# Performance work log

Hardware: AMD Instinct MI355X
Metric: run time of the kernel (lower is better)

## Reference

```python
"""Hybrid diffusion / flow-matching backbone layer over latent tokens with a context prefix.

Each trunk layer has two pre-norm residual sub-layers, both adaLN-modulated (shift, scale, gate
from SiLU(cond) through a per-layer linear map):
  1. parallel token mixers on one combined input projection:
       - bidirectional HGRN2 gated linear recurrence (state expansion, per-layer forget lower bound,
         chunkwise form); each latent scan starts from its direction's final context state
       - FNet Fourier mixing: real part of the 2-D DFT over (positions, group channels), 4 groups
     each branch projected to D_MODEL, merged by per-channel sigmoid gates, then one output projection
  2. PEER product-key retrieval of single-neuron experts.
Context tokens use the same weights, are modulated by c_ctx and only read context tokens.
A final RMSNorm is applied to the latent stream.

Inputs : x (BATCH, SEQ, D_MODEL), c (BATCH, D_MODEL), ctx (BATCH, CTX_LEN, D_MODEL), c_ctx (D_MODEL,)
         plus per-layer parameters (see setup_inputs).
Output : latent stream (BATCH, SEQ, D_MODEL).
"""
import jax, jax.numpy as jnp
from jax import lax

D_MODEL = 1024
BATCH = 8
SEQ = 4096
DEPTH = 1

CTX_LEN = 256
EPS = 1e-6
HG_HEADS = 4
HG_DK = 128
HG_DV = 128
HG_WIDTH = HG_HEADS * HG_DK
CHUNK = 64
FT_GROUPS = 4
FT_GROUP_W = 128
FT_WIDTH = FT_GROUPS * FT_GROUP_W
IN_COLS = 5 * HG_WIDTH + FT_WIDTH + 2 * D_MODEL
SPLIT_POINTS = (HG_WIDTH, 2 * HG_WIDTH, 3 * HG_WIDTH, 4 * HG_WIDTH, 5 * HG_WIDTH,
                5 * HG_WIDTH + FT_WIDTH, 5 * HG_WIDTH + FT_WIDTH + D_MODEL)
PEER_HEADS = 8
PEER_NKEYS = 128
PEER_EXPERTS = PEER_NKEYS * PEER_NKEYS
PEER_DKEY = 256
PEER_TOPK = 16
PEER_TOKEN_BLOCK = 128


def _rmsnorm(x, g):
    x32 = x.astype(jnp.float32)
    y = x32 * lax.rsqrt(jnp.mean(x32 * x32, axis=-1, keepdims=True) + EPS)
    return y.astype(x.dtype) * g


def _modulate(x, g, shift, scale):
    return _rmsnorm(x, g) * (1.0 + scale) + shift


def _heads(t, n_heads):
    b, l, _ = t.shape
    return t.reshape(b, l, n_heads, -1).transpose(0, 2, 1, 3)


def _flip(t):
    return jnp.flip(t, axis=2)


def _forget(z, lb):
    return lb + (1.0 - lb) * jax.nn.sigmoid(_heads(z, HG_HEADS).astype(jnp.float32))


def _hgrn2_scan(q, f, v, s0):
    """HGRN2 recurrence S_t = diag(f_t) S_{t-1} + (1 - f_t) i_t^T, o_t = S_t^T q_t, chunkwise.
    q, f: (B, H, L, DK); v: (B, H, L, DV); s0: (B, H, DK, DV). Returns o (B,H,L,DV) f32, final state."""
    b_, h_, l_, dk = q.shape
    n = l_ // CHUNK
    f32 = jnp.float32
    rs = lambda t: t.reshape(b_, h_, n, CHUNK, t.shape[-1])
    q32 = rs(q.astype(f32) * (dk ** -0.5))
    logf = rs(jnp.log(f))
    k = rs(1.0 - f)
    v32 = rs(v.astype(f32))
    b = jnp.cumsum(logf, axis=3)
    b_mid = b[:, :, :, CHUNK // 2 - 1:CHUNK // 2, :]
    b_last = b[:, :, :, -1:, :]
    a = jnp.einsum('bhnik,bhnjk->bhnij', q32 * jnp.exp(b - b_mid), k * jnp.exp(b_mid - b))
    mask = jnp.tril(jnp.ones((CHUNK, CHUNK), dtype=bool))
    a = jnp.where(mask, a, 0.0)
    o_intra = jnp.einsum('bhnij,bhnjv->bhniv', a, v32)
    q_dec = q32 * jnp.exp(b)
    k_dec = k * jnp.exp(b_last - b)
    decay = jnp.exp(b_last[:, :, :, 0, :])

    def step(s, xs):
        qd, kd, vc, dc = xs
        o = jnp.einsum('bhck,bhkv->bhcv', qd, s)
        s = dc[..., None] * s + jnp.einsum('bhck,bhcv->bhkv', kd, vc)
        return s, o

    xs = (jnp.moveaxis(q_dec, 2, 0), jnp.moveaxis(k_dec, 2, 0),
          jnp.moveaxis(v32, 2, 0), jnp.moveaxis(decay, 2, 0))
    s_final, o_inter = lax.scan(step, s0.astype(f32), xs)
    o = o_intra + jnp.moveaxis(o_inter, 0, 2)
    return o.reshape(b_, h_, l_, -1), s_final


def _hgrn2_final_state(f, v):
    """Final HGRN2 state of a scan from zero state: sum_s diag(prod_{r>s} f_r)(1 - f_s) v_s^T."""
    b = jnp.cumsum(jnp.log(f), axis=2)
    k_dec = (1.0 - f) * jnp.exp(b[:, :, -1:, :] - b)
    return jnp.einsum('bhlk,bhlv->bhkv', k_dec, v.astype(jnp.float32))


def _fourier(t):
    """Real part of the 2-D DFT over (positions, group channels) for each channel group."""
    b_, l_, _ = t.shape
    t32 = t.astype(jnp.float32).reshape(b_, l_, FT_GROUPS, FT_GROUP_W)
    y = jnp.fft.fftn(t32, axes=(1, 3), norm='ortho').real
    return y.reshape(b_, l_, FT_WIDTH).astype(t.dtype)


def _merge(o_hg, zg, zft, zgh, zgf, hg_norm_g, w_hg_out, w_ft_out, w_out):
    """Branch outputs -> D_MODEL each, per-channel sigmoid gates, single output projection."""
    dt = zg.dtype
    o = o_hg * lax.rsqrt(jnp.mean(o_hg * o_hg, axis=-1, keepdims=True) + EPS) * hg_norm_g[:, None, :]
    b_, h_, l_, dv = o.shape
    o = o.transpose(0, 2, 1, 3).reshape(b_, l_, h_ * dv).astype(dt) * jax.nn.silu(zg)
    y_hg = o @ w_hg_out
    y_ft = _fourier(zft) @ w_ft_out
    y = jax.nn.sigmoid(zgh) * y_hg + jax.nn.sigmoid(zgf) * y_ft
    return y @ w_out


def _peer(u, w_q, sub_keys, u_tab, v_tab):
    """PEER: 8 heads, product keys (2 x 128 sub-keys), top-16 per half, top-16 of 256, softmax."""
    b_, l_, d = u.shape
    xt = u.reshape(-1, PEER_TOKEN_BLOCK, d)

    def block(xb):
        t = xb.shape[0]
        q = (xb @ w_q).reshape(t, PEER_HEADS, 2, PEER_DKEY // 2)
        s = jnp.einsum('thpk,hpnk->thpn', q, sub_keys).astype(jnp.float32)
        sv, si = lax.top_k(s, PEER_TOPK)
        cand = sv[:, :, 0, :, None] + sv[:, :, 1, None, :]
        cidx = si[:, :, 0, :, None] * PEER_NKEYS + si[:, :, 1, None, :]
        cv, ci = lax.top_k(cand.reshape(t, PEER_HEADS, PEER_TOPK * PEER_TOPK), PEER_TOPK)
        eidx = jnp.take_along_axis(cidx.reshape(t, PEER_HEADS, PEER_TOPK * PEER_TOPK), ci, axis=-1)
        gates = jax.nn.softmax(cv, axis=-1)
        ue = jnp.take(u_tab, eidx, axis=0)
        act = jax.nn.gelu(jnp.einsum('thkd,td->thk', ue, xb), approximate=False)
        ve = jnp.take(v_tab, eidx, axis=0)
        w = (gates * act.astype(jnp.float32)).astype(v_tab.dtype)
        return jnp.einsum('thk,thkd->td', w, ve)

    return lax.map(block, xt).reshape(b_, l_, d)


def setup_inputs(seed: int = 0) -> dict:
    key = jax.random.key(seed)
    ks = jax.random.split(key, 20)
    nrm = lambda k, shape, s: jax.random.normal(k, shape, jnp.float32) * s
    return {
        "x": nrm(ks[0], (BATCH, SEQ, D_MODEL), 1.0),
        "c": nrm(ks[1], (BATCH, D_MODEL), 1.0),
        "ctx": nrm(ks[2], (BATCH, CTX_LEN, D_MODEL), 1.0),
        "c_ctx": nrm(ks[3], (D_MODEL,), 1.0),
        "w_ada": nrm(ks[4], (DEPTH, D_MODEL, 6 * D_MODEL), 0.5 * D_MODEL ** -0.5),
        "b_ada": nrm(ks[5], (DEPTH, 6 * D_MODEL), 0.02),
        "norm_mix_g": 1.0 + nrm(ks[6], (DEPTH, D_MODEL), 0.02),
        "norm_ffn_g": 1.0 + nrm(ks[7], (DEPTH, D_MODEL), 0.02),
        "w_in": nrm(ks[8], (DEPTH, D_MODEL, IN_COLS), D_MODEL ** -0.5),
        "hg_lb_f": nrm(ks[9], (DEPTH + 1, HG_WIDTH), 0.1),
        "hg_lb_b": nrm(ks[10], (DEPTH + 1, HG_WIDTH), 0.1),
        "hg_norm_g": 1.0 + nrm(ks[11], (DEPTH, HG_HEADS, HG_DV), 0.02),
        "w_hg_out": nrm(ks[12], (DEPTH, HG_WIDTH, D_MODEL), HG_WIDTH ** -0.5),
        "w_ft_out": nrm(ks[13], (DEPTH, FT_WIDTH, D_MODEL), FT_WIDTH ** -0.5),
        "w_out": nrm(ks[14], (DEPTH, D_MODEL, D_MODEL), D_MODEL ** -0.5),
        "peer_w_q": nrm(ks[15], (DEPTH, D_MODEL, PEER_HEADS * PEER_DKEY), D_MODEL ** -0.5),
        "peer_sub_keys": nrm(ks[16], (DEPTH, PEER_HEADS, 2, PEER_NKEYS, PEER_DKEY // 2), (PEER_DKEY // 2) ** -0.5),
        "peer_u": nrm(ks[17], (DEPTH, PEER_EXPERTS, D_MODEL), D_MODEL ** -0.5),
        "peer_v": nrm(ks[18], (DEPTH, PEER_EXPERTS, D_MODEL), PEER_HEADS ** -0.5),
        "final_norm_g": 1.0 + nrm(ks[19], (D_MODEL,), 0.02),
    }


def reference(x, c, ctx, c_ctx, w_ada, b_ada, norm_mix_g, norm_ffn_g, w_in, hg_lb_f, hg_lb_b,
              hg_norm_g, w_hg_out, w_ft_out, w_out, peer_w_q, peer_sub_keys, peer_u, peer_v,
              final_norm_g):
    lb_f_all = jnp.cumsum(jax.nn.softmax(hg_lb_f.astype(jnp.float32), axis=0), axis=0)
    lb_b_all = jnp.cumsum(jax.nn.softmax(hg_lb_b.astype(jnp.float32), axis=0), axis=0)
    h, hc = x, ctx
    for l in range(DEPTH):
        lb_f = lb_f_all[l].reshape(HG_HEADS, 1, HG_DK)
        lb_b = lb_b_all[l].reshape(HG_HEADS, 1, HG_DK)
        mod = jax.nn.silu(c) @ w_ada[l] + b_ada[l]
        sh1, sc1, g1, sh2, sc2, g2 = jnp.split(mod[:, None, :], 6, axis=-1)
        modc = jax.nn.silu(c_ctx) @ w_ada[l] + b_ada[l]
        sh1c, sc1c, g1c, sh2c, sc2c, g2c = jnp.split(modc, 6)

        uc = _modulate(hc, norm_mix_g[l], sh1c, sc1c)
        if l < DEPTH - 1:
            qc, ffc, fbc, ic, gc, ftc, ghc, gfc = jnp.split(uc @ w_in[l], SPLIT_POINTS, axis=-1)
            ffc, fbc = _forget(ffc, lb_f), _forget(fbc, lb_b)
            vc, qch = _heads(ic, HG_HEADS), _heads(qc, HG_HEADS)
            zeros = jnp.zeros((hc.shape[0], HG_HEADS, HG_DK, HG_DV), jnp.float32)
            oc_f, s_f = _hgrn2_scan(qch, ffc, vc, zeros)
            oc_b, s_b = _hgrn2_scan(_flip(qch), _flip(fbc), _flip(vc), zeros)
            hc = hc + g1c * _merge(oc_f + _flip(oc_b), gc, ftc, ghc, gfc,
                                   hg_norm_g[l], w_hg_out[l], w_ft_out[l], w_out[l])
            hc = hc + g2c * _peer(_modulate(hc, norm_ffn_g[l], sh2c, sc2c),
                                  peer_w_q[l], peer_sub_keys[l], peer_u[l], peer_v[l])
        else:
            ffc, fbc, ic = jnp.split(uc @ w_in[l][:, HG_WIDTH:4 * HG_WIDTH], 3, axis=-1)
            vc = _heads(ic, HG_HEADS)
            s_f = _hgrn2_final_state(_forget(ffc, lb_f), vc)
            s_b = _hgrn2_final_state(_flip(_forget(fbc, lb_b)), _flip(vc))

        u = _modulate(h, norm_mix_g[l], sh1, sc1)
        q, ff, fb, i, g, ft, gh, gf = jnp.split(u @ w_in[l], SPLIT_POINTS, axis=-1)
        qh, vh = _heads(q, HG_HEADS), _heads(i, HG_HEADS)
        o_f, _ = _hgrn2_scan(qh, _forget(ff, lb_f), vh, s_f)
        o_b, _ = _hgrn2_scan(_flip(qh), _flip(_forget(fb, lb_b)), _flip(vh), s_b)
        h = h + g1 * _merge(o_f + _flip(o_b), g, ft, gh, gf,
                            hg_norm_g[l], w_hg_out[l], w_ft_out[l], w_out[l])
        h = h + g2 * _peer(_modulate(h, norm_ffn_g[l], sh2, sc2),
                           peer_w_q[l], peer_sub_keys[l], peer_u[l], peer_v[l])
    return _rmsnorm(h, final_norm_g)
```

## Files before the change

### kernel.hip

```cpp
#include <hip/hip_runtime.h>
#include <hip/hip_cooperative_groups.h>
#include <cstdio>
#include <cstdint>
namespace cg = cooperative_groups;
#define LAS __attribute__((address_space(3)))
namespace pg8 {
#define PG8_LAS __attribute__((address_space(3)))
typedef _Float16 f16x8 __attribute__((ext_vector_type(8)));
typedef float f32x4 __attribute__((ext_vector_type(4)));
typedef unsigned u32x4 __attribute__((ext_vector_type(4)));
typedef unsigned u32x2 __attribute__((ext_vector_type(2)));
constexpr int BM = 256, BK = 64, HALF = 128, HTB = HALF * BK * 2, STAGE_BYTES = 8 * HTB, NXCD = 8, WGM = 8;

__host__ __device__ __forceinline__ int lds_byte(int r, int c) { const int st = (r >> 4) * 2 + (c >> 5), rr = r & 15, cc = c & 31, ob = rr * 64 + cc * 2; return st * 1024 + (ob ^ (((ob >> 9) & 1) << 5)); }
__host__ __device__ __forceinline__ void stage_rc(int b, int& R, int& C) { const int st = b / 1024, sb = b % 1024, swz = sb ^ (((sb >> 9) & 1) << 5); R = (st >> 1) * 16 + swz / 64; C = (st & 1) * 32 + (swz % 64) / 2; }
__host__ __device__ __forceinline__ int perm32(int rho) { const int n = rho >> 4, i = rho & 15; return 8 * (i >> 2) + 4 * n + (i & 3); }

struct Unit { int pm, pn; };
struct Gemm { const void* A; const void* Bt; int lda, ldb, K; };

struct TileOrder {
    int nM, nN, nwg, G, c, rep;
    __device__ void init(int nM_, int nN_, int G_, int c_, int rep_ = 1) { nM = nM_; nN = nN_; nwg = nM * nN; G = G_; c = c_; rep = rep_; }
    __device__ bool map(long L, Unit& u) const {
// ... 203 lines not shown
constexpr size_t OFF_LBK = 282 * MiB;
constexpr size_t OFF_V = 316 * MiB;
constexpr size_t OFF_G = 350 * MiB;
constexpr size_t OFF_Y1 = 382 * MiB;
constexpr size_t OFF_DFT256 = 512 * 1024;
constexpr size_t OFF_YFT = 446 * MiB;
constexpr size_t OFF_USTATE = 446 * MiB;
constexpr size_t OFF_DLOG = 460 * MiB;
constexpr size_t WS_NEED = 510 * MiB;
constexpr size_t OFF_GH = 216 * MiB;
constexpr size_t OFF_GF = 280 * MiB;
constexpr size_t OFF_Y = 152 * MiB;
constexpr size_t OFF_U2 = 20 * MiB;
constexpr size_t OFF_TU = 478 * MiB;
constexpr size_t OFF_TV = 494 * MiB;
constexpr size_t OFF_QX = 120 * MiB;
constexpr size_t OFF_SU = 768 * 1024;
constexpr size_t OFF_SV = 832 * 1024;
constexpr size_t OFF_SX = 205 * MiB;
constexpr size_t OFF_SC = 216 * MiB;
constexpr size_t OFF_EIDX = 152 * MiB;
constexpr size_t OFF_GATE = 168 * MiB;
constexpr size_t OFF_W = 184 * MiB;
constexpr size_t OFF_PSS = 200 * MiB;
constexpr size_t OFF_PACT = 216 * MiB;
constexpr size_t OFF_PO = 216 * MiB;
constexpr size_t OFF_SIDE = 88 * MiB;
constexpr int CTL_RANK = 4096;
constexpr size_t CTL_ZERO_BYTES = 32 * 1024;

struct Params { const float* in[20]; float* out; unsigned char* ws; int ph_lo, ph_hi; };

__device__ __forceinline__ unsigned pk2(float a, float b) { h16x2 v = {(h16)a, (h16)b}; return __builtin_bit_cast(unsigned, v); }
__device__ __forceinline__ float wave_sum(float v) {
#pragma unroll
    for (int o = 32; o >= 1; o >>= 1) v += __shfl_xor(v, o);
    return v; }
__device__ __forceinline__ float sigmoidf_(float z) { return 1.0f / (1.0f + __expf(-z)); }

constexpr int N_MOD = 192, N_LB = 1, N_TRA = 640, N_TRG = 512, N_TRHG = 128, N_TRFT = 128, N_TROUT = 256, N_WF = 128, N_WSF = 256, N_DFT = 1;
constexpr int P0_TOTAL = N_MOD + N_LB + N_TRA + N_TRG + N_TRHG + N_TRFT + N_TROUT + N_WF + N_WSF + N_DFT;

__device__ __forceinline__ void p0_mod(const Params& p, LAS float* sm, int idx) {
    const int tid = threadIdx.x;
    for (int i = tid; i < 9 * 1024; i += NTHREADS) { const int r = i >> 10, k = i & 1023; const float c = (r < 8) ? p.in[1][r * 1024 + k] : p.in[3][k]; sm[i] = c / (1.0f + __expf(-c)); }
    __syncthreads();
    const int col = tid & 31, ks = tid >> 5;
    float acc[9];
#pragma unroll
    for (int r = 0; r < 9; ++r) acc[r] = 0.f;
    const float* w = p.in[4] + (size_t)(ks * 64) * 6144 + idx * 32 + col;
#pragma unroll 8
    for (int k = 0; k < 64; ++k) { const float wv = w[(size_t)k * 6144];
#pragma unroll
        for (int r = 0; r < 9; ++r) acc[r] += sm[r * 1024 + ks * 64 + k] * wv; }
    LAS float* red = sm + 9 * 1024;
#pragma unroll
    for (int r = 0; r < 9; ++r) red[(ks * 9 + r) * 32 + col] = acc[r];
    __syncthreads();
    float* mod = (float*)(p.ws + OFF_MOD);
    if (tid < 288) { const int r = tid >> 5, c = tid & 31; float s = 0.f;
#pragma unroll
        for (int q = 0; q < 16; ++q) s += red[(q * 9 + r) * 32 + c];
        mod[r * 6144 + idx * 32 + c] = s + p.in[5][idx * 32 + c]; }
    __syncthreads();
}
__device__ __forceinline__ void p0_lb(const Params& p) {
    const int tid = threadIdx.x; float* lb = (float*)(p.ws + OFF_LB);
    if (tid < 512) { lb[tid] = 1.0f / (1.0f + expf(p.in[9][512 + tid] - p.in[9][tid])); lb[512 + tid] = 1.0f / (1.0f + expf(p.in[10][512 + tid] - p.in[10][tid])); }
}
__device__ __forceinline__ void p0_transpose(const float* src, int ld_src, int ncol0, h16* dst, int ld_dst, int nktiles, int item, LAS float* sm) {
    const int tid = threadIdx.x, kt = item % nktiles, nt = item / nktiles;
    { const int n = tid & 63, kk = tid >> 6;
#pragma unroll
      for (int ps = 0; ps < 8; ++ps) { const int k = kk + 8 * ps; sm[k * 65 + n] = src[(size_t)(kt * 64 + k) * ld_src + ncol0 + nt * 64 + n]; } }
    __syncthreads();
    { const int k = tid & 63, nn = tid >> 6;
#pragma unroll
      for (int ps = 0; ps < 8; ++ps) { const int n = nn + 8 * ps; dst[(size_t)(nt * 64 + n) * ld_dst + kt * 64 + k] = (h16)sm[k * 65 + n]; } }
    __syncthreads();
}
__device__ __forceinline__ void p0_wf(const Params& p, LAS float* sm, int item) {
    const int tid = threadIdx.x, dt = item & 15, part = (item >> 4) & 1, g = item >> 5, d0 = dt * 64;
    LAS float* w = sm; LAS float* trig = sm + 64 * 129;
    for (int i = tid; i < 64 * 128; i += NTHREADS) { const int dl = i >> 7, n2 = i & 127; w[dl * 129 + n2] = p.in[8][(size_t)(d0 + dl) * 5120 + 2560 + g * 128 + n2]; }
    if (tid < 128) trig[tid] = part ? sinpif((float)tid / 64.0f) : cospif((float)tid / 64.0f);
    __syncthreads();
    const int dl = tid & 63, kg = tid >> 6; h16* WF = (h16*)(p.ws + OFF_WF);
#pragma unroll 1
    for (int kk = 0; kk < 16; ++kk) { const int k2 = kg * 16 + kk; float s = 0.f;
#pragma unroll 4
        for (int n2 = 0; n2 < 128; ++n2) s += w[dl * 129 + n2] * trig[(k2 * n2) & 127];
        WF[(size_t)(part * 512 + g * 128 + k2) * 1024 + d0 + dl] = (h16)(s * 0.08838834764831845f); }
    __syncthreads();
}
__device__ __forceinline__ void p0_wsf(const Params& p, LAS float* sm, int item) {
    const int tid = threadIdx.x, dt = item & 15, hp = item >> 4, d0 = dt * 64;
    LAS float* wq = sm; LAS float* sk = sm + 8256;
    for (int i = tid; i < 64 * 128; i += NTHREADS) { const int dl = i >> 7, k = i & 127; wq[dl * 129 + k] = p.in[15][(size_t)(d0 + dl) * 2048 + hp * 128 + k]; }
    for (int i = tid; i < 128 * 128; i += NTHREADS) sk[i] = p.in[16][(size_t)hp * 16384 + i];
    __syncthreads();
    const int dl = tid & 63, ng = tid >> 6; h16* WS = (h16*)(p.ws + OFF_WS);
#pragma unroll 1
    for (int nn = 0; nn < 16; ++nn) { const int n = ng * 16 + nn; float s = 0.f;
#pragma unroll 4
        for (int k = 0; k < 128; ++k) s += wq[dl * 129 + k] * sk[n * 128 + k];
        WS[(size_t)(hp * 128 + n) * 1024 + d0 + dl] = (h16)s; }
    __syncthreads();
}
__device__ __forceinline__ void p0_dft256(const Params& p) {
    h16* M = (h16*)(p.ws + OFF_DFT256);
    for (int e = threadIdx.x; e < 256 * 512; e += NTHREADS) { const int c = e >> 9, k = e & 511, part = k >> 8, a = k & 255; const int m = (a * c) & 255;
        M[e] = (h16)((part ? sinpif((float)m / 128.0f) : cospif((float)m / 128.0f)) * 0.25f); }
}
__device__ __forceinline__ void phase0(const Params& p, LAS unsigned char* lds) {
    LAS float* sm = (LAS float*)lds;
    for (int it = blockIdx.x; it < P0_TOTAL; it += gridDim.x) {
        int i = it;
        if (i < N_MOD) { p0_mod(p, sm, i); continue; } i -= N_MOD;
        if (i < N_LB) { p0_lb(p); continue; } i -= N_LB;
        if (i < N_TRA) { p0_transpose(p.in[8], 5120, 0, (h16*)(p.ws + OFF_WA), 1024, 16, i, sm); continue; } i -= N_TRA;
        if (i < N_TRG) { p0_transpose(p.in[8], 5120, 3072, (h16*)(p.ws + OFF_WG), 1024, 16, i, sm); continue; } i -= N_TRG;
        if (i < N_TRHG) { p0_transpose(p.in[12], 1024, 0, (h16*)(p.ws + OFF_WHG), 512, 8, i, sm); continue; } i -= N_TRHG;
        if (i < N_TRFT) { p0_transpose(p.in[13], 1024, 0, (h16*)(p.ws + OFF_WFT), 512, 8, i, sm); continue; } i -= N_TRFT;
        if (i < N_TROUT) { p0_transpose(p.in[14], 1024, 0, (h16*)(p.ws + OFF_WOUT), 1024, 16, i, sm); continue; } i -= N_TROUT;
        if (i < N_WF) { p0_wf(p, sm, i); continue; } i -= N_WF;
        if (i < N_WSF) { p0_wsf(p, sm, i); continue; } i -= N_WSF;
        p0_dft256(p);
    }
}

__device__ __forceinline__ void modulate_rows(const float* src, h16* dst, int nrows, const float* gvec, const float* mod, int sh_off, int sc_off, int ctx_rows, signed char* qdst = nullptr, float* qscale = nullptr) {
    const int wave = threadIdx.x >> 6, lane = threadIdx.x & 63;
    for (int row = blockIdx.x * 8 + wave; row < nrows; row += gridDim.x * 8) {
        const int mr = ctx_rows ? 8 : (row >> 12);
        const float* x = src + (size_t)row * D;
        f32x4 v[4]; float ss = 0.f;
#pragma unroll
        for (int j = 0; j < 4; ++j) { v[j] = *(const f32x4*)(x + j * 256 + lane * 4); ss += v[j].x * v[j].x + v[j].y * v[j].y + v[j].z * v[j].z + v[j].w * v[j].w; }
        ss = wave_sum(ss);
        const float rstd = rsqrtf(ss * (1.0f / D) + EPS);
        float amax = 0.f;
#pragma unroll
        for (int j = 0; j < 4; ++j) { const int c = j * 256 + lane * 4;
            const f32x4 gg = *(const f32x4*)(gvec + c), sc = *(const f32x4*)(mod + mr * 6144 + sc_off + c), sh = *(const f32x4*)(mod + mr * 6144 + sh_off + c);
            const f32x4 o = (v[j] * rstd) * gg * (sc + 1.0f) + sh; v[j] = o;
            amax = fmaxf(amax, fmaxf(fmaxf(fabsf(o.x), fabsf(o.y)), fmaxf(fabsf(o.z), fabsf(o.w))));
            u32x2 w; w.x = pk2(o.x, o.y); w.y = pk2(o.z, o.w);
            *(u32x2*)(dst + (size_t)row * D + c) = w; }
        if (qdst) {
#pragma unroll
            for (int o = 32; o >= 1; o >>= 1) amax = fmaxf(amax, __shfl_xor(amax, o));
            const float qs = amax > 0.f ? amax * (1.0f / 127.0f) : 1.0f, inv = 1.0f / qs;
#pragma unroll
            for (int j = 0; j < 4; ++j) { const int c = j * 256 + lane * 4;
                const int q0 = (int)rintf(v[j].x * inv), q1 = (int)rintf(v[j].y * inv), q2 = (int)rintf(v[j].z * inv), q3 = (int)rintf(v[j].w * inv);
                *(unsigned*)(qdst + (size_t)row * D + c) = (unsigned)(q0 & 255) | ((unsigned)(q1 & 255) << 8) | ((unsigned)(q2 & 255) << 16) | ((unsigned)(q3 & 255) << 24); }
            if (lane == 0) qscale[row] = qs;
        }
    }
}

struct EpiA {
    static constexpr bool PERM = true, TRANS = true;
    unsigned char* ws;
    __device__ __forceinline__ void operator()(const f32x4 (&acc)[2][2][4][2], const pg8::Unit& u, int wr, int wc, int fr, int fq) const {
        const int ty = u.pn >> 1;
        h16* base = (h16*)(ws + (ty == 0 ? OFF_Q : ty == 1 ? OFF_LF : ty == 2 ? OFF_LBK : ty == 3 ? OFF_V : OFF_G));
        const float* lb = (const float*)(ws + OFF_LB) + (ty == 2 ? 512 : 0);
        const int row0 = u.pm * 256 + wr * 64 + fr, col0 = (u.pn & 1) * 256 + wc * 32 + 8 * fq;
#pragma unroll
        for (int bj = 0; bj < 2; ++bj) {
            float lbv[8];
            if (ty == 1 || ty == 2) {
#pragma unroll
                for (int j = 0; j < 8; ++j) lbv[j] = lb[col0 + bj * 128 + j];
            }
#pragma unroll
            for (int ai = 0; ai < 2; ++ai)
#pragma unroll
                for (int m = 0; m < 4; ++m) {
                    float v[8];
#pragma unroll
                    for (int j = 0; j < 4; ++j) { v[j] = acc[ai][bj][m][0][j]; v[4 + j] = acc[ai][bj][m][1][j]; }
                    if (ty == 0) {
#pragma unroll
                        for (int j = 0; j < 8; ++j) v[j] *= 0.08838834764831845f;
                    } else if (ty == 1 || ty == 2) {
#pragma unroll
                        for (int j = 0; j < 8; ++j) v[j] = __logf(lbv[j] + (1.0f - lbv[j]) * sigmoidf_(v[j]));
// ... 269 lines not shown
        *(LAS u32x4*)(lds + bw_t0 + HG_KDT) = (u32x4){kd0[0], kd0[1], kd0[2], kd0[3]};
        *(LAS u32x4*)(lds + bw_t1 + HG_KDT) = (u32x4){kd1[0], kd1[1], kd1[2], kd1[3]};
        *(LAS u32x4*)(lds + bw_t0 + HG_VT) = (u32x4){vt0[0], vt0[1], vt0[2], vt0[3]};
        *(LAS u32x4*)(lds + bw_t1 + HG_VT) = (u32x4){vt1[0], vt1[1], vt1[2], vt1[3]};
        __syncthreads();
        if (ch + 1 < ch_hi) { const bool lat2 = FULL && ((ch + 1) >= LC / 64);
#pragma unroll
            for (int r = 0; r < 8; ++r) { const unsigned eo = (unsigned)hgrn_row((ch + 1) * 64 + 8 * wave + r, b, dir) * 512u + chan;
                lfr[r] = *(const unsigned*)(LF + eo); vr[r] = *(const unsigned*)(V + eo); qr[r] = lat2 ? *(const unsigned*)(Q + eo) : 0u; } }
        if (latent) {
#pragma unroll
            for (int rep = 0; rep < 2; ++rep) {
                const int tile = wave + 8 * rep;
                if (tile < 10) {
                    const int ti = tile < 1 ? 0 : tile < 3 ? 1 : tile < 6 ? 2 : 3, si = tile - (ti * (ti + 1)) / 2;
                    f32x4 acc = (f32x4){0.f, 0.f, 0.f, 0.f};
                    LAS unsigned char* pa = lds + br_rm + HG_KT + 16 * si * HG_RP; LAS unsigned char* pb = lds + br_rm + HG_QT + 16 * ti * HG_RP;
#pragma unroll
                    for (int kk = 0; kk < 4; ++kk) acc = __builtin_amdgcn_mfma_f32_16x16x32_bf16(*(LAS s16x8*)(pa + 64 * kk), *(LAS s16x8*)(pb + 64 * kk), acc, 0, 0, 0);
                    const int t = 16 * ti + fr, s0 = 16 * si + 4 * fq;
                    if (ti == si) {
#pragma unroll
                        for (int j = 0; j < 4; ++j) acc[j] = (s0 + j <= t) ? acc[j] : 0.f; }
                    *(LAS u32x2*)(lds + HG_AM + t * 128 + ((((s0 >> 3)) ^ (fr & 7)) << 4) + (s0 & 7) * 2) = (u32x2){cvt_pk_bf16(acc[0], acc[1]), cvt_pk_bf16(acc[2], acc[3])};
                }
            }
        }
        __syncthreads();
        const s16x8 vf0 = *(LAS s16x8*)(lds + br_v0), vf1 = *(LAS s16x8*)(lds + br_v1);
        if (latent) {
            s16x8 sfrag[4];
#pragma unroll
            for (int kk = 0; kk < 4; ++kk) { const unsigned w0 = cvt_pk_bf16(S[2 * kk][0], S[2 * kk][1]), w1 = cvt_pk_bf16(S[2 * kk][2], S[2 * kk][3]),
                                                          w2 = cvt_pk_bf16(S[2 * kk + 1][0], S[2 * kk + 1][1]), w3 = cvt_pk_bf16(S[2 * kk + 1][2], S[2 * kk + 1][3]);
                sfrag[kk] = __builtin_bit_cast(s16x8, (u32x4){w0, w1, w2, w3}); }
#pragma unroll
            for (int ti = 0; ti < 4; ++ti) {
                f32x4 acc = (f32x4){0.f, 0.f, 0.f, 0.f};
                acc = __builtin_amdgcn_mfma_f32_16x16x32_bf16(vf0, *(LAS s16x8*)(lds + br_a0 + 2048 * ti), acc, 0, 0, 0);
                if (ti >= 2) acc = __builtin_amdgcn_mfma_f32_16x16x32_bf16(vf1, *(LAS s16x8*)(lds + br_a1 + 2048 * ti), acc, 0, 0, 0);
#pragma unroll
                for (int kk = 0; kk < 4; ++kk) {
                    const s16x4 lo = *(LAS s16x4*)(lds + br_qd + 16 * ti * HG_RP + 64 * kk), hi = *(LAS s16x4*)(lds + br_qd + 16 * ti * HG_RP + 64 * kk + 32);
                    const s16x8 bf = (s16x8){lo[0], lo[1], lo[2], lo[3], hi[0], hi[1], hi[2], hi[3]};
                    acc = __builtin_amdgcn_mfma_f32_16x16x32_bf16(sfrag[kk], bf, acc, 0, 0, 0); }
                const unsigned oo = (unsigned)hgrn_row(ch * 64 + 16 * ti + fr, b, dir) * 512u + (unsigned)(h * 128 + 16 * wave + 4 * fq);
                *(u32x2*)(O + oo) = (u32x2){pk2(acc[0], acc[1]), pk2(acc[2], acc[3])};
            }
        }
#pragma unroll
        for (int m = 0; m < 8; ++m) {
            const f32x4 dc = *(LAS f32x4*)(DEC + 16 * m + 4 * fq);
            S[m] = S[m] * dc;
            S[m] = __builtin_amdgcn_mfma_f32_16x16x32_bf16(*(LAS s16x8*)(lds + br_k0 + 2048 * m), vf0, S[m], 0, 0, 0);
            S[m] = __builtin_amdgcn_mfma_f32_16x16x32_bf16(*(LAS s16x8*)(lds + br_k1 + 2048 * m), vf1, S[m], 0, 0, 0);
        }
    }
    if (!FULL) {
        float* U = USTATE + (size_t)(item * 3 + seg) * 16384;
#pragma unroll
        for (int m = 0; m < 8; ++m)
#pragma unroll
            for (int j = 0; j < 4; ++j) U[(16 * m + 4 * fq + j) * 128 + 16 * wave + fr] = S[m][j];
        if (wave == 0) *(f32x2*)(DLOG + (size_t)(item * 3 + seg) * 128 + 2 * kp) = (f32x2){dl0, dl1};
    }
    __syncthreads();
}

__device__ __forceinline__ void fft1_phase(const Params& p, LAS unsigned char* lds, int first_item, int item_stride) {
    LAS float* ctab = (LAS float*)lds;
    LAS float* w16 = ctab + 4096;
    for (int i = threadIdx.x; i < 4096; i += NTHREADS) ctab[i] = cospif((float)i / 2048.0f);
    if (threadIdx.x < 16) { w16[threadIdx.x] = cospif((float)threadIdx.x / 8.0f); w16[16 + threadIdx.x] = sinpif((float)threadIdx.x / 8.0f); }
    __syncthreads();
    const h16* F = (const h16*)(p.ws + OFF_FTT); h16* Y1 = (h16*)(p.ws + OFF_Y1);
    const int ap = threadIdx.x & 127, gl = threadIdx.x >> 7;
    for (int item = first_item; item < 8 * 128; item += item_stride) {
        const int b = item >> 7, gk = (item & 127) * 4 + gl;
        float zr[16][2], zi[16][2];
        const h16* src = F + ((size_t)(b * 512 + gk) * 2) * 4096 + 2 * ap;
#pragma unroll
        for (int r = 0; r < 16; ++r) { const h16x2 c2 = *(const h16x2*)(src + 256 * r), s2 = *(const h16x2*)(src + 4096 + 256 * r);
            zr[r][0] = (float)c2[0]; zr[r][1] = (float)c2[1]; zi[r][0] = -(float)s2[0]; zi[r][1] = -(float)s2[1]; }
#pragma unroll 1
        for (int d = 0; d < 16; ++d) {
            float yr[2] = {0.f, 0.f}, yi[2] = {0.f, 0.f};
#pragma unroll
            for (int r = 0; r < 16; ++r) { const int m = (r * d) & 15; const float cs = w16[m], sn = w16[16 + m];
#pragma unroll
                for (int j = 0; j < 2; ++j) { yr[j] += zr[r][j] * cs + zi[r][j] * sn; yi[j] += zi[r][j] * cs - zr[r][j] * sn; } }
            float ore[2], oim[2];
#pragma unroll
            for (int j = 0; j < 2; ++j) { const int t = ((2 * ap + j) * d) & 4095; const float ct = ctab[t], st = ctab[(t - 1024) & 4095];
                ore[j] = (yr[j] * ct + yi[j] * st) * 0.0625f; oim[j] = (yi[j] * ct - yr[j] * st) * 0.0625f; }
            h16* dst = Y1 + ((size_t)((b * 16 + d) * 512 + gk)) * 512 + 2 * ap;
            *(unsigned*)dst = pk2(ore[0], ore[1]); *(unsigned*)(dst + 256) = pk2(oim[0], oim[1]);
        }
    }
    __syncthreads();
}

__device__ __forceinline__ void a1_prepass(const Params& p) {
    const int wave = threadIdx.x >> 6, lane = threadIdx.x & 63;
    const h16* OF = (const h16*)(p.ws + OFF_OF); const h16* OB = (const h16*)(p.ws + OFF_OB); h16* G = (h16*)(p.ws + OFF_G);
    const float* hgn = p.in[11];
    for (int t = blockIdx.x * 8 + wave; t < T; t += gridDim.x * 8) {
        const size_t off = (size_t)t * 512 + lane * 8;
        const h16x8 a = *(const h16x8*)(OF + off), bq = *(const h16x8*)(OB + off), g = *(const h16x8*)(G + off);
        float o[8]; float ss = 0.f;
#pragma unroll
        for (int j = 0; j < 8; ++j) { o[j] = (float)a[j] + (float)bq[j]; ss += o[j] * o[j]; }
        ss += __shfl_xor(ss, 1); ss += __shfl_xor(ss, 2); ss += __shfl_xor(ss, 4); ss += __shfl_xor(ss, 8);
        const float rstd = rsqrtf(ss * (1.0f / 128.0f) + EPS);
        float r[8];
#pragma unroll
        for (int j = 0; j < 8; ++j) r[j] = o[j] * rstd * hgn[lane * 8 + j] * (float)g[j];
        u32x4 w; w.x = pk2(r[0], r[1]); w.y = pk2(r[2], r[3]); w.z = pk2(r[4], r[5]); w.w = pk2(r[6], r[7]);
        *(u32x4*)(G + off) = w;
    }
}

__device__ __forceinline__ void convert_tables(const Params& p) {
    const int wave = threadIdx.x >> 6, lane = threadIdx.x & 63;
    for (int r2 = blockIdx.x * 8 + wave; r2 < 2 * 16384; r2 += gridDim.x * 8) {
        const int tb = r2 >> 14, e = r2 & 16383;
        const float* src = (tb ? p.in[18] : p.in[17]) + (size_t)e * D + lane * 16;
        f32x4 v[4]; float amax = 0.f;
#pragma unroll
        for (int j = 0; j < 4; ++j) { v[j] = *(const f32x4*)(src + 4 * j); amax = fmaxf(amax, fmaxf(fmaxf(fabsf(v[j].x), fabsf(v[j].y)), fmaxf(fabsf(v[j].z), fabsf(v[j].w)))); }
#pragma unroll
        for (int o = 32; o >= 1; o >>= 1) amax = fmaxf(amax, __shfl_xor(amax, o));
        const float qs = amax > 0.f ? amax * (1.0f / 127.0f) : 1.0f, inv = 1.0f / qs;
        const int bias = 0;
        u32x4 w;
#pragma unroll
        for (int j = 0; j < 4; ++j) { const int q0 = (int)rintf(v[j].x * inv) + bias, q1 = (int)rintf(v[j].y * inv) + bias, q2 = (int)rintf(v[j].z * inv) + bias, q3 = (int)rintf(v[j].w * inv) + bias;
            w[j] = (unsigned)(q0 & 255) | ((unsigned)(q1 & 255) << 8) | ((unsigned)(q2 & 255) << 16) | ((unsigned)(q3 & 255) << 24); }
        unsigned char* dst = p.ws + (tb ? OFF_TV : OFF_TU);
        *(u32x4*)(dst + ((size_t)(lane >> 3) * 16384 + e) * 128 + (lane & 7) * 16) = w;
        if (lane == 0) ((float*)(p.ws + (tb ? OFF_SV : OFF_SU)))[e] = qs;
    }
}

__device__ __forceinline__ unsigned f2key(float x) { const unsigned b = __builtin_bit_cast(unsigned, x); return b ^ ((b >> 31) ? 0xFFFFFFFFu : 0x80000000u); }
__device__ __forceinline__ float key2f(unsigned u) { const unsigned b = (u & 0x80000000u) ? (u ^ 0x80000000u) : ~u; return __builtin_bit_cast(float, b); }
__device__ __forceinline__ unsigned umax3(unsigned a, unsigned b, unsigned c) { return max(max(a, b), c); }
#define CE_DESC(a, b) do { const unsigned hi_ = max(a, b), lo_ = min(a, b); a = hi_; b = lo_; } while (0)
template <int N> __device__ __forceinline__ void sort16_desc(unsigned (&k)[N], const int base) {
#pragma unroll
    for (int size = 2; size <= 16; size *= 2)
#pragma unroll
        for (int stride = size / 2; stride > 0; stride /= 2)
#pragma unroll
            for (int i = 0; i < 16; ++i) { const int j = i ^ stride;
                if (j > i) { if ((i & size) == 0 || size == 16) CE_DESC(k[base + i], k[base + j]); else CE_DESC(k[base + j], k[base + i]); } }
}
template <int N> __device__ __forceinline__ void merge16_desc(unsigned (&k)[N], const int a, const int b) {
#pragma unroll
    for (int i = 0; i < 16; ++i) k[a + i] = max(k[a + i], k[b + 15 - i]);
#pragma unroll
    for (int stride = 8; stride > 0; stride /= 2)
#pragma unroll
        for (int i = 0; i < 16; ++i) if ((i & stride) == 0) CE_DESC(k[a + i], k[a + i + stride]);
}
__device__ __forceinline__ void top16_of_128(const float* sc, unsigned (&out)[16]) {
    unsigned s[128];
#pragma unroll
    for (int i = 0; i < 32; ++i) { const f32x4 t = *(const f32x4*)(sc + i * 4);
#pragma unroll
        for (int j = 0; j < 4; ++j) s[4 * i + j] = (f2key(t[j]) & ~127u) | (unsigned)(127 - (4 * i + j)); }
#pragma unroll
    for (int g = 0; g < 8; ++g) sort16_desc(s, 16 * g);
    merge16_desc(s, 0, 16); merge16_desc(s, 32, 48); merge16_desc(s, 64, 80); merge16_desc(s, 96, 112);
    merge16_desc(s, 0, 32); merge16_desc(s, 64, 96);
    merge16_desc(s, 0, 64);
#pragma unroll
    for (int i = 0; i < 16; ++i) out[i] = s[i];
}
__device__ __forceinline__ void topk_phase(const Params& p, LAS unsigned char* lds) {
// ... 354 lines not shown
```

Measured before the change: 2.182 ms.

## Replace 16-point naive DFT with radix-4 FFT and register-block weight precompute loops

The 16-point inner DFT in fft1_phase is replaced by a two-stage radix-4 decomposition with compile-time twiddles, cutting the multiply-add count and the LDS twiddle lookups. The p0_wf and p0_wsf weight-folding loops are restructured so each thread accumulates 16 outputs in registers, reading vectorized float4 rows from a precomputed trig table or a transposed sub-key table in LDS. This trades more registers and extra LDS space for fewer scalar LDS reads and less loop overhead.

```diff
diff --git a/kernel.hip b/kernel.hip
--- a/kernel.hip
+++ b/kernel.hip
@@ -309,30 +309,44 @@
 }
 __device__ __forceinline__ void p0_wf(const Params& p, LAS float* sm, int item) {
     const int tid = threadIdx.x, dt = item & 15, part = (item >> 4) & 1, g = item >> 5, d0 = dt * 64;
-    LAS float* w = sm; LAS float* trig = sm + 64 * 129;
+    LAS float* w = sm; LAS float* TT = sm + 8256; LAS float* trig = sm + 8256 + 16384;
+    if (tid < 128) trig[tid] = part ? sinpif((float)tid / 64.0f) : cospif((float)tid / 64.0f);
     for (int i = tid; i < 64 * 128; i += NTHREADS) { const int dl = i >> 7, n2 = i & 127; w[dl * 129 + n2] = p.in[8][(size_t)(d0 + dl) * 5120 + 2560 + g * 128 + n2]; }
-    if (tid < 128) trig[tid] = part ? sinpif((float)tid / 64.0f) : cospif((float)tid / 64.0f);
+    __syncthreads();
+    for (int i = tid; i < 128 * 128; i += NTHREADS) { const int n2 = i >> 7, k2 = i & 127; TT[i] = trig[(k2 * n2) & 127]; }
     __syncthreads();
     const int dl = tid & 63, kg = tid >> 6; h16* WF = (h16*)(p.ws + OFF_WF);
-#pragma unroll 1
-    for (int kk = 0; kk < 16; ++kk) { const int k2 = kg * 16 + kk; float s = 0.f;
-#pragma unroll 4
-        for (int n2 = 0; n2 < 128; ++n2) s += w[dl * 129 + n2] * trig[(k2 * n2) & 127];
-        WF[(size_t)(part * 512 + g * 128 + k2) * 1024 + d0 + dl] = (h16)(s * 0.08838834764831845f); }
+    float s[16];
+#pragma unroll
+    for (int j = 0; j < 16; ++j) s[j] = 0.f;
+#pragma unroll 2
+    for (int n2 = 0; n2 < 128; ++n2) { const float wv = w[dl * 129 + n2];
+#pragma unroll
+        for (int q = 0; q < 4; ++q) { const f32x4 tv = *(LAS f32x4*)(TT + n2 * 128 + kg * 16 + 4 * q);
+#pragma unroll
+            for (int j = 0; j < 4; ++j) s[4 * q + j] += wv * tv[j]; } }
+#pragma unroll
+    for (int j = 0; j < 16; ++j) WF[(size_t)(part * 512 + g * 128 + kg * 16 + j) * 1024 + d0 + dl] = (h16)(s[j] * 0.08838834764831845f);
     __syncthreads();
 }
 __device__ __forceinline__ void p0_wsf(const Params& p, LAS float* sm, int item) {
     const int tid = threadIdx.x, dt = item & 15, hp = item >> 4, d0 = dt * 64;
-    LAS float* wq = sm; LAS float* sk = sm + 8256;
+    LAS float* wq = sm; LAS float* skT = sm + 8256;
     for (int i = tid; i < 64 * 128; i += NTHREADS) { const int dl = i >> 7, k = i & 127; wq[dl * 129 + k] = p.in[15][(size_t)(d0 + dl) * 2048 + hp * 128 + k]; }
-    for (int i = tid; i < 128 * 128; i += NTHREADS) sk[i] = p.in[16][(size_t)hp * 16384 + i];
+    for (int i = tid; i < 128 * 128; i += NTHREADS) { const int n = i >> 7, k = i & 127; skT[k * 128 + n] = p.in[16][(size_t)hp * 16384 + i]; }
     __syncthreads();
     const int dl = tid & 63, ng = tid >> 6; h16* WS = (h16*)(p.ws + OFF_WS);
-#pragma unroll 1
-    for (int nn = 0; nn < 16; ++nn) { const int n = ng * 16 + nn; float s = 0.f;
-#pragma unroll 4
-        for (int k = 0; k < 128; ++k) s += wq[dl * 129 + k] * sk[n * 128 + k];
-        WS[(size_t)(hp * 128 + n) * 1024 + d0 + dl] = (h16)s; }
+    float s[16];
+#pragma unroll
+    for (int j = 0; j < 16; ++j) s[j] = 0.f;
+#pragma unroll 2
+    for (int k = 0; k < 128; ++k) { const float wv = wq[dl * 129 + k];
+#pragma unroll
+        for (int q = 0; q < 4; ++q) { const f32x4 tv = *(LAS f32x4*)(skT + k * 128 + ng * 16 + 4 * q);
+#pragma unroll
+            for (int j = 0; j < 4; ++j) s[4 * q + j] += wv * tv[j]; } }
+#pragma unroll
+    for (int j = 0; j < 16; ++j) WS[(size_t)(hp * 128 + ng * 16 + j) * 1024 + d0 + dl] = (h16)s[j];
     __syncthreads();
 }
 __device__ __forceinline__ void p0_dft256(const Params& p) {
@@ -768,19 +782,40 @@
 #pragma unroll
         for (int r = 0; r < 16; ++r) { const h16x2 c2 = *(const h16x2*)(src + 256 * r), s2 = *(const h16x2*)(src + 4096 + 256 * r);
             zr[r][0] = (float)c2[0]; zr[r][1] = (float)c2[1]; zi[r][0] = -(float)s2[0]; zi[r][1] = -(float)s2[1]; }
-#pragma unroll 1
-        for (int d = 0; d < 16; ++d) {
-            float yr[2] = {0.f, 0.f}, yi[2] = {0.f, 0.f};
-#pragma unroll
-            for (int r = 0; r < 16; ++r) { const int m = (r * d) & 15; const float cs = w16[m], sn = w16[16 + m];
-#pragma unroll
-                for (int j = 0; j < 2; ++j) { yr[j] += zr[r][j] * cs + zi[r][j] * sn; yi[j] += zi[r][j] * cs - zr[r][j] * sn; } }
-            float ore[2], oim[2];
-#pragma unroll
-            for (int j = 0; j < 2; ++j) { const int t = ((2 * ap + j) * d) & 4095; const float ct = ctab[t], st = ctab[(t - 1024) & 4095];
-                ore[j] = (yr[j] * ct + yi[j] * st) * 0.0625f; oim[j] = (yi[j] * ct - yr[j] * st) * 0.0625f; }
+        float ur[4][4][2], ui[4][4][2];
+#pragma unroll
+        for (int r0 = 0; r0 < 4; ++r0)
+#pragma unroll
+            for (int j = 0; j < 2; ++j) {
+                const float a0r = zr[r0][j], a0i = zi[r0][j], a1r = zr[4 + r0][j], a1i = zi[4 + r0][j], a2r = zr[8 + r0][j], a2i = zi[8 + r0][j], a3r = zr[12 + r0][j], a3i = zi[12 + r0][j];
+                const float s0r = a0r + a2r, s0i = a0i + a2i, s1r = a0r - a2r, s1i = a0i - a2i, s2r = a1r + a3r, s2i = a1i + a3i, s3r = a1r - a3r, s3i = a1i - a3i;
+                float xr[4], xi[4];
+                xr[0] = s0r + s2r; xi[0] = s0i + s2i; xr[2] = s0r - s2r; xi[2] = s0i - s2i;
+                xr[1] = s1r + s3i; xi[1] = s1i - s3r;
+                xr[3] = s1r - s3i; xi[3] = s1i + s3r;
+#pragma unroll
+                for (int d0 = 0; d0 < 4; ++d0) { const int m = r0 * d0;
+                    const float cs = (m == 0) ? 1.f : (m == 1) ? 0.92387953251f : (m == 2) ? 0.70710678119f : (m == 3) ? 0.38268343237f : (m == 4) ? 0.f : (m == 6) ? -0.70710678119f : -0.92387953251f;
+                    const float sn = (m == 0) ? 0.f : (m == 1) ? 0.38268343237f : (m == 2) ? 0.70710678119f : (m == 3) ? 0.92387953251f : (m == 4) ? 1.f : (m == 6) ? 0.70710678119f : -0.38268343237f;
+                    ur[r0][d0][j] = xr[d0] * cs + xi[d0] * sn; ui[r0][d0][j] = xi[d0] * cs - xr[d0] * sn; } }
+#pragma unroll
+        for (int d0 = 0; d0 < 4; ++d0) {
+            float yr4[4][2], yi4[4][2];
+#pragma unroll
+            for (int j = 0; j < 2; ++j) {
+                const float a0r = ur[0][d0][j], a0i = ui[0][d0][j], a1r = ur[1][d0][j], a1i = ui[1][d0][j], a2r = ur[2][d0][j], a2i = ui[2][d0][j], a3r = ur[3][d0][j], a3i = ui[3][d0][j];
+                const float s0r = a0r + a2r, s0i = a0i + a2i, s1r = a0r - a2r, s1i = a0i - a2i, s2r = a1r + a3r, s2i = a1i + a3i, s3r = a1r - a3r, s3i = a1i - a3i;
+                yr4[0][j] = s0r + s2r; yi4[0][j] = s0i + s2i; yr4[2][j] = s0r - s2r; yi4[2][j] = s0i - s2i;
+                yr4[1][j] = s1r + s3i; yi4[1][j] = s1i - s3r; yr4[3][j] = s1r - s3i; yi4[3][j] = s1i + s3r; }
+#pragma unroll
+            for (int d1 = 0; d1 < 4; ++d1) { const int d = d0 + 4 * d1;
+                float ore[2], oim[2];
+#pragma unroll
+                for (int j = 0; j < 2; ++j) { const int t = ((2 * ap + j) * d) & 4095; const float ct = ctab[t], st = ctab[(t - 1024) & 4095];
+                    ore[j] = (yr4[d1][j] * ct + yi4[d1][j] * st) * 0.0625f; oim[j] = (yi4[d1][j] * ct - yr4[d1][j] * st) * 0.0625f; }
             h16* dst = Y1 + ((size_t)((b * 16 + d) * 512 + gk)) * 512 + 2 * ap;
             *(unsigned*)dst = pk2(ore[0], ore[1]); *(unsigned*)(dst + 256) = pk2(oim[0], oim[1]);
+            }
         }
     }
     __syncthreads();
```

Result: faster. 2.092 ms (-4.1%).
